# Performance work log

Hardware: AMD Instinct MI355X
Metric: run time of the kernel (lower is better)

## Reference

```python
import jax
import jax.numpy as jnp
from jax import lax
import numpy as np

D_MODEL = 1024
BATCH = 16
SEQ = 256
DEPTH = 4
DEC_BATCH = 4
DEC_SEQ = 2048
PAST_LEN = 256

GRID_W = 64
N_MIXERS = 3
N_POOL = len(range(0, DEPTH, N_MIXERS))
N_MLA = len(range(1, DEPTH, N_MIXERS))
N_NA = len(range(2, DEPTH, N_MIXERS))

POOL_WINDOWS = (2, 4, 8, 16)
POOL_GROUPS = len(POOL_WINDOWS)
POOL_GROUP_DIM = D_MODEL // POOL_GROUPS

MLA_HEADS = 8
QK_NOPE = 128
QK_ROPE = 64
V_HEAD = 128
Q_LORA = D_MODEL // 2
KV_LORA = D_MODEL // 4
MLA_WIDTH = MLA_HEADS * V_HEAD
MLA_SCALE = (QK_NOPE + QK_ROPE) ** -0.5

NA_HEADS = 16
NA_HEAD_DIM = 64
NA_WIDTH = NA_HEADS * NA_HEAD_DIM
NA_WIN_R = 8
NA_WIN_C = 16
NA_Q_COLS = 16
NA_K_COLS = 2 * NA_WIN_C
NA_SCALE = NA_HEAD_DIM ** -0.5

Q_BLOCK = 128
ROPE_BASE = 10000.0
LN_EPS = 1e-5
RMS_EPS = 1e-6
NEG_INF = -1e30
DEEPNORM_ALPHA = (2 * DEPTH) ** 0.25
DEEPNORM_BETA = (8 * DEPTH) ** -0.25


def layer_norm(x, g, b):
    xf = x.astype(jnp.float32)
    mu = jnp.mean(xf, -1, keepdims=True)
    var = jnp.mean(jnp.square(xf - mu), -1, keepdims=True)
    return ((xf - mu) * lax.rsqrt(var + LN_EPS) * g + b).astype(x.dtype)


def rms_norm(x, g):
    xf = x.astype(jnp.float32)
    return (xf * lax.rsqrt(jnp.mean(xf * xf, -1, keepdims=True) + RMS_EPS) * g).astype(x.dtype)


def adaln(cond, w, b):
    m = jax.nn.silu(cond) @ w + b
    return jnp.split(m[:, None, :], 3, axis=-1)


def axial_rope(x):
    L, dr = x.shape[1], x.shape[-1]
    nf = dr // 4
    inv = ROPE_BASE ** (-jnp.arange(nf, dtype=jnp.float32) / nf)
    t = jnp.arange(L)
    pos = jnp.stack([t // GRID_W, t % GRID_W], -1).astype(jnp.float32)
    ang = pos[:, :, None] * inv
    shape = (1, L) + (1,) * (x.ndim - 3) + (2, nf)
    cos = jnp.cos(ang).reshape(shape)
    sin = jnp.sin(ang).reshape(shape)
    xs = x.astype(jnp.float32).reshape(x.shape[:-1] + (2, 2 * nf))
    x1, x2 = jnp.split(xs, 2, axis=-1)
    out = jnp.concatenate([x1 * cos - x2 * sin, x1 * sin + x2 * cos], -1)
    return out.reshape(x.shape).astype(x.dtype)


def blocked_attention(q, k, v, scale):
    B, Lq, H, dk = q.shape
    nb = Lq // Q_BLOCK
    qb = q.reshape(B, nb, Q_BLOCK, H, dk).transpose(1, 0, 2, 3, 4)

    def one_block(qblk):
        s = jnp.einsum('bqhd,bkhd->bhqk', qblk, k).astype(jnp.float32) * scale
        p = jax.nn.softmax(s, axis=-1)
        return jnp.einsum('bhqk,bkhd->bqhd', p.astype(v.dtype), v)

    o = lax.map(one_block, qb)
    return o.transpose(1, 0, 2, 3, 4).reshape(B, Lq, H, v.shape[-1])


def pool_branch(h, w_in, w_grp, scale, w_out):
    u, z = jnp.split(h @ w_in, 2, axis=-1)
    B, L, _ = u.shape
    ug = u.reshape(B, L, POOL_GROUPS, POOL_GROUP_DIM).astype(jnp.float32)
    csum = jnp.concatenate([jnp.zeros_like(ug[:, :1]), jnp.cumsum(ug, axis=1)], axis=1)
    t = jnp.arange(L)[:, None]
    w = jnp.array(POOL_WINDOWS)[None, :]
    lo = jnp.clip(t - w // 2, 0, L)
    hi = jnp.clip(t + w - w // 2, 0, L)
    gi = jnp.arange(POOL_GROUPS)[None, :]
    win_sum = csum[:, hi, gi] - csum[:, lo, gi]
    cnt = (hi - lo).astype(jnp.float32)[None, :, :, None]
    mixed = (win_sum / cnt - ug).astype(h.dtype)
    mixed = jnp.einsum('blgc,gcd->blgd', mixed, w_grp).reshape(B, L, D_MODEL) * scale
    return (mixed * jax.nn.silu(z)) @ w_out


def mla_inputs(h, w_in, q_norm, w_uq, kv_norm):
    B, L, _ = h.shape
    cq, ckv, kr, z = jnp.split(h @ w_in, [Q_LORA, Q_LORA + KV_LORA, Q_LORA + KV_LORA + QK_ROPE], axis=-1)
    q = (rms_norm(cq, q_norm) @ w_uq).reshape(B, L, MLA_HEADS, QK_NOPE + QK_ROPE)
    return q, rms_norm(ckv, kv_norm), kr, z


def mla_keys_values(ckv, kr, w_ukv):
    B, L, _ = ckv.shape
    kv = (ckv @ w_ukv).reshape(B, L, MLA_HEADS, QK_NOPE + V_HEAD)
    k_nope, v = jnp.split(kv, [QK_NOPE], axis=-1)
    k = jnp.concatenate([k_nope, jnp.broadcast_to(kr[:, :, None, :], (B, L, MLA_HEADS, QK_ROPE))], axis=-1)
    return k, v


def mla_context(h, w_in, q_norm, w_uq, kv_norm, w_ukv, w_out):
    B, L, _ = h.shape
    q, ckv, kr, z = mla_inputs(h, w_in, q_norm, w_uq, kv_norm)
    k, v = mla_keys_values(ckv, kr, w_ukv)
    o = blocked_attention(q, k, v, MLA_SCALE)
    y = (o.reshape(B, L, MLA_WIDTH) * jax.nn.silu(z)) @ w_out
    return y, ckv, kr


def mla_latent(h, ckv_ctx, kr_ctx, w_in, q_norm, w_uq, kv_norm, w_ukv, w_out):
    B, L, _ = h.shape
    q, ckv, kr, z = mla_inputs(h, w_in, q_norm, w_uq, kv_norm)
    q = jnp.concatenate([q[..., :QK_NOPE], axial_rope(q[..., QK_NOPE:])], axis=-1)
    k_ctx, v_ctx = mla_keys_values(ckv_ctx, kr_ctx, w_ukv)
    k_lat, v_lat = mla_keys_values(ckv, axial_rope(kr), w_ukv)
    k = jnp.concatenate([k_ctx, k_lat], axis=1)
    v = jnp.concatenate([v_ctx, v_lat], axis=1)
    o = blocked_attention(q, k, v, MLA_SCALE)
    return (o.reshape(B, L, MLA_WIDTH) * jax.nn.silu(z)) @ w_out


def na_inputs(h, w_in):
    B, L, _ = h.shape
    q, k, v, z = jnp.split(h @ w_in, 4, axis=-1)
    shp = (B, L, NA_HEADS, NA_HEAD_DIM)
    return q.reshape(shp), k.reshape(shp), v.reshape(shp), z


def na_context(h, w_in, w_out):
    B, L, _ = h.shape
    q, k, v, z = na_inputs(h, w_in)
    o = blocked_attention(q, k, v, NA_SCALE)
    y = (o.reshape(B, L, NA_WIDTH) * jax.nn.silu(z)) @ w_out
    return y, k, v


def neighbourhood_attention(q, k, v, k_ctx, v_ctx, rpb):
    B, L, H, dh = q.shape
    rows = L // GRID_W
    kr = min(NA_WIN_R, rows)
    ncb = GRID_W // NA_Q_COLS
    qcols = np.arange(GRID_W).reshape(ncb, NA_Q_COLS)
    cstart = np.clip(qcols - NA_WIN_C // 2, 0, GRID_W - NA_WIN_C)
    bstart = np.clip(np.arange(ncb) * NA_Q_COLS - NA_WIN_C // 2, 0, GRID_W - NA_K_COLS)
    kcols = bstart[:, None] + np.arange(NA_K_COLS)
    col_valid = (kcols[:, None, :] >= cstart[:, :, None]) & (kcols[:, None, :] < cstart[:, :, None] + NA_WIN_C)
    dc_idx = np.clip(kcols[:, None, :] - qcols[:, :, None] + NA_WIN_C - 1, 0, 2 * NA_WIN_C - 2)
    qg = q.reshape(B, rows, GRID_W, H, dh).transpose(1, 0, 2, 3, 4)
    kg = k.reshape(B, rows, GRID_W, H, dh)
    vg = v.reshape(B, rows, GRID_W, H, dh)
    n_loc = kr * NA_K_COLS

    def row_block(args):
        r, q_r = args
        rs = jnp.clip(r - kr // 2, 0, rows - kr)
        kb = lax.dynamic_slice_in_dim(kg, rs, kr, axis=1)[:, :, kcols]
        vb = lax.dynamic_slice_in_dim(vg, rs, kr, axis=1)[:, :, kcols]
        qb = q_r.reshape(B, ncb, NA_Q_COLS, H, dh)
        s_loc = jnp.einsum('bjqhd,bajkhd->bhjqak', qb, kb).astype(jnp.float32) * NA_SCALE
        dr_idx = rs + jnp.arange(kr) - r + NA_WIN_R - 1
        bias = rpb[:, dr_idx[:, None, None, None], dc_idx[None]]
        s_loc = s_loc + bias.transpose(0, 2, 3, 1, 4)[None].astype(jnp.float32)
        s_loc = jnp.where(col_valid[None, None, :, :, None, :], s_loc, NEG_INF)
        s_loc = s_loc.reshape(B, H, ncb, NA_Q_COLS, n_loc)
        s_ctx = jnp.einsum('bjqhd,bchd->bhjqc', qb, k_ctx).astype(jnp.float32) * NA_SCALE
        p = jax.nn.softmax(jnp.concatenate([s_loc, s_ctx], axis=-1), axis=-1).astype(v.dtype)
        p_loc = p[..., :n_loc].reshape(B, H, ncb, NA_Q_COLS, kr, NA_K_COLS)
        o = jnp.einsum('bhjqak,bajkhd->bjqhd', p_loc, vb) + jnp.einsum('bhjqc,bchd->bjqhd', p[..., n_loc:], v_ctx)
        return o.reshape(B, GRID_W, H, dh)

    o = lax.map(row_block, (jnp.arange(rows), qg))
    return o.transpose(1, 0, 2, 3, 4).reshape(B, L, H * dh)


def na_latent(h, k_ctx, v_ctx, w_in, rpb, w_out):
    q, k, v, z = na_inputs(h, w_in)
    o = neighbourhood_attention(q, k, v, k_ctx, v_ctx, rpb)
    return (o * jax.nn.silu(z)) @ w_out


def setup_inputs(seed: int = 0) -> dict:
    key = jax.random.key(seed)
    ks = jax.random.split(key, 25)
    f32 = jnp.float32
    nrm = lambda k, shape, s=1.0: jax.random.normal(k, shape, f32) * s
    D = D_MODEL
    return {
        'x_prompt': nrm(ks[0], (BATCH, SEQ, D)),
        'x_sample': nrm(ks[1], (DEC_BATCH, DEC_SEQ, D)),
        'cache_mla_ckv': nrm(ks[2], (DEC_BATCH, N_MLA, PAST_LEN, KV_LORA)),
        'cache_mla_krope': nrm(ks[3], (DEC_BATCH, N_MLA, PAST_LEN, QK_ROPE)),
        'cache_na_k': nrm(ks[4], (DEC_BATCH, N_NA, PAST_LEN, NA_HEADS, NA_HEAD_DIM)),
        'cache_na_v': nrm(ks[5], (DEC_BATCH, N_NA, PAST_LEN, NA_HEADS, NA_HEAD_DIM)),
        'c': nrm(ks[6], (DEC_BATCH, D)),
        'c_ctx': nrm(ks[7], (D,)),
        'ada_w': nrm(ks[8], (DEPTH, D, 3 * D), 0.5 * D ** -0.5),
        'ada_b': nrm(ks[9], (DEPTH, 3 * D), 0.02),
        'ln_g': 1.0 + nrm(ks[10], (DEPTH, D), 0.02),
        'ln_b': nrm(ks[11], (DEPTH, D), 0.02),
        'pool_w_in': nrm(ks[12], (N_POOL, D, 2 * D), D ** -0.5),
        'pool_w_grp': nrm(ks[13], (N_POOL, POOL_GROUPS, POOL_GROUP_DIM, POOL_GROUP_DIM), POOL_GROUP_DIM ** -0.5),
        'pool_scale': 1.0 + nrm(ks[14], (N_POOL, D), 0.02),
        'pool_w_out': nrm(ks[15], (N_POOL, D, D), DEEPNORM_BETA * D ** -0.5),
        'mla_w_in': nrm(ks[16], (N_MLA, D, Q_LORA + KV_LORA + QK_ROPE + MLA_WIDTH), D ** -0.5),
        'mla_q_norm': 1.0 + nrm(ks[17], (N_MLA, Q_LORA), 0.02),
        'mla_w_uq': nrm(ks[18], (N_MLA, Q_LORA, MLA_HEADS * (QK_NOPE + QK_ROPE)), Q_LORA ** -0.5),
        'mla_kv_norm': 1.0 + nrm(ks[19], (N_MLA, KV_LORA), 0.02),
        'mla_w_ukv': nrm(ks[20], (N_MLA, KV_LORA, MLA_HEADS * (QK_NOPE + V_HEAD)), KV_LORA ** -0.5),
        'mla_w_out': nrm(ks[21], (N_MLA, MLA_WIDTH, D), DEEPNORM_BETA * MLA_WIDTH ** -0.5),
        'na_w_in': nrm(ks[22], (N_NA, D, 4 * NA_WIDTH), D ** -0.5),
        'na_rpb': nrm(ks[23], (N_NA, NA_HEADS, 2 * NA_WIN_R - 1, 2 * NA_WIN_C - 1), 0.1),
        'na_w_out': nrm(ks[24], (N_NA, NA_WIDTH, D), DEEPNORM_BETA * NA_WIDTH ** -0.5),
    }


def reference(x_prompt, x_sample, cache_mla_ckv, cache_mla_krope, cache_na_k, cache_na_v, c, c_ctx,
              ada_w, ada_b, ln_g, ln_b, pool_w_in, pool_w_grp, pool_scale, pool_w_out,
              mla_w_in, mla_q_norm, mla_w_uq, mla_kv_norm, mla_w_ukv, mla_w_out,
              na_w_in, na_rpb, na_w_out):
    yp = x_prompt
    ys = x_sample
# ... rest of the reference not shown
```

## Files before the change

kernel.hip:

```cpp
#include <hip/hip_runtime.h>
#include <hip/hip_cooperative_groups.h>
#include <stdint.h>
#include <string.h>
#include <stdio.h>
namespace cg = cooperative_groups;

#ifndef MULTI_LAUNCH
#define MULTI_LAUNCH 0
#endif

typedef __attribute__((ext_vector_type(8))) short bf16x8;
typedef __attribute__((ext_vector_type(4))) float f32x4;
typedef __attribute__((ext_vector_type(16))) float f32x16;
typedef __attribute__((ext_vector_type(4))) uint32_t u32x4;
typedef unsigned short u16;
#define DI __device__ __forceinline__
#define MFMA32(a, b, c) __builtin_amdgcn_mfma_f32_32x32x16_bf16((a), (b), (c), 0, 0, 0)
#define MFMA16(a, b, c) __builtin_amdgcn_mfma_f32_16x16x32_bf16((a), (b), (c), 0, 0, 0)

constexpr int TC = 4096, TL = 8192, T = 12288;
constexpr int KVR = 4096 + 4 * 2304;
constexpr float LOG2E = 1.4426950408889634f;
constexpr float ALPHA = 1.681792830507429f;
constexpr float MLA_QS = 0.07216878364870323f * LOG2E;
constexpr float NA_QS = 0.125f * LOG2E;
constexpr int SMEM_BYTES = 81920;
constexpr int NPHASE = 22;

constexpr size_t OUT_YS = 4194304, OUT_CKV = 12582912, OUT_KR = 13631488, OUT_NAK = 13893632, OUT_NAV = 18087936;

struct MatDesc { const float* src; u16* dst; int K, Nsrc, Ndst, tile0; };

struct Params {
  const float *x_prompt, *x_sample, *cache_ckv, *cache_kr, *cache_nak, *cache_nav, *c, *c_ctx, *ada_w, *ada_b, *ln_g, *ln_b;
  const float *pool_scale, *mla_q_norm, *mla_kv_norm, *na_rpb;
  float* out;
  float* mod;
  u16 *H, *SZ;
  u16 *Wpin, *Wgrp, *Wpout, *Wmin, *Wuq, *Wukv, *Wmout, *Wnin, *Wnout;
  u16 *U, *MIX, *PM;
  float* RAW; u16 *AO, *CQN, *CKVN, *KR, *Q, *KN, *VT;
  u16 *NQ, *NK, *NVT, *NAO;
  unsigned* bar;
  MatDesc mats[18];
  int nmat_tiles; int pad0;
};

DI float bf2f(u16 v) { return __uint_as_float(((uint32_t)v) << 16); }
typedef __attribute__((ext_vector_type(2))) float f32x2;
typedef __attribute__((ext_vector_type(2))) __bf16 bf16x2_t;
DI uint32_t pk2(float a, float b) { f32x2 v = {a, b}; return __builtin_bit_cast(uint32_t, __builtin_convertvector(v, bf16x2_t)); }
DI u16 f2bf(float x) { return (u16)(pk2(x, x) & 0xffffu); }
DI float silu(float v) { return v / (1.f + __expf(-v)); }
DI int cond_of(int t) { return t < TC ? 0 : 1 + ((t - TC) >> 11); }
DI int kvrow_of(int t) { return t < TC ? t : TC + ((t - TC) >> 11) * 2304 + 256 + ((t - TC) & 2047); }
DI int perm16(int key) { const int k = key & 15; return (key & ~15) | (k & 3) | ((k >> 1) & 4) | ((k << 1) & 8); }
DI float wave_sum(float v) {
#pragma unroll
  for (int o = 32; o >= 1; o >>= 1) v += __shfl_xor(v, o);
  return v;
}

#define XB_TMO      128
#define XB_XCNT(j)  (256  + 64 * (j))
#define XB_XSUB(j)  (1280 + 64 * (j))
#define XB_XGEN(j)  (2304 + 64 * (j))
#define XB_TOP      3328
#define XB_TOPGEN   3392
#define XCD_BAR_WORDS 3456
#define XB_SPIN_CAP (1u << 22)
#define LAS __attribute__((address_space(3)))
DI unsigned xb_ld(unsigned* p) { return __hip_atomic_load(p, __ATOMIC_RELAXED, __HIP_MEMORY_SCOPE_AGENT); }
DI unsigned xb_add(unsigned* p, unsigned v) { return __hip_atomic_fetch_add(p, v, __ATOMIC_RELAXED, __HIP_MEMORY_SCOPE_AGENT); }
DI unsigned xb_xcc_id() { return (unsigned)__builtin_amdgcn_s_getreg((3 << 11) | 20) & 0xFu; }
#define XB_SPIN(cond, bar) do { unsigned _sp = 0; while (cond) { __builtin_amdgcn_s_sleep(1); \
    if ((++_sp & 255u) == 0u) { if (xb_ld(&(bar)[XB_TMO])) break; if (_sp > XB_SPIN_CAP) { atomicAdd(&(bar)[XB_TMO], 1u); break; } } } } while (0)
struct XcdBarrier { unsigned* bar; unsigned x; unsigned nloc, nx; };
DI XcdBarrier xcd_barrier_post(unsigned* bar) {
  XcdBarrier b; b.bar = bar; b.x = xb_xcc_id(); b.nloc = 0u; b.nx = 0u;
  if (threadIdx.x == 0) (void)xb_add(&bar[XB_XCNT(b.x)], 1u);
  return b;
}
DI void xcd_barrier_complete(unsigned* bar, unsigned x, unsigned& nloc, unsigned& nx) {
  const unsigned G = gridDim.x * gridDim.y * gridDim.z;
  unsigned sum, cnt, mine, sp = 0u;
  for (;;) {
    sum = 0u; cnt = 0u; mine = 0u;
#pragma unroll
    for (unsigned j = 0; j < 16; ++j) { const unsigned c = xb_ld(&bar[XB_XCNT(j)]); sum += c; cnt += (c > 0u) ? 1u : 0u; mine = (j == x) ? c : mine; }
    if (sum == G) break;
    __builtin_amdgcn_s_sleep(1);
    if ((++sp & 255u) == 0u) { if (xb_ld(&bar[XB_TMO])) break; if (sp > XB_SPIN_CAP) { atomicAdd(&bar[XB_TMO], 1u); break; } }
  }
  nloc = mine > 0u ? mine : 1u; nx = cnt > 0u ? cnt : 1u;
}
DI void xcd_barrier(XcdBarrier& b) {
  asm volatile("s_waitcnt vmcnt(0)" ::: "memory");
  __syncthreads();
  unsigned nloc = b.nloc, nx = b.nx;
  if (threadIdx.x == 0) {
    unsigned* bar = b.bar;
    __builtin_amdgcn_s_waitcnt(0);
    if (nloc == 0u) { xcd_barrier_complete(bar, b.x, nloc, nx); }
    const unsigned old = xb_add(&bar[XB_XSUB(b.x)], 1u);
    const unsigned gen = old / nloc;
    if (old + 1u == (gen + 1u) * nloc) {
      __builtin_amdgcn_fence(__ATOMIC_RELEASE, "agent");
      asm volatile("s_waitcnt vmcnt(0)" ::: "memory");
      const unsigned og = xb_add(&bar[XB_TOP], 1u);
      const unsigned tg = og / nx;
      if (og + 1u == (tg + 1u) * nx) xb_add(&bar[XB_TOPGEN], 1u);
      else XB_SPIN(xb_ld(&bar[XB_TOPGEN]) == tg, bar);
      __builtin_amdgcn_fence(__ATOMIC_ACQUIRE, "agent");
      xb_add(&bar[XB_XGEN(b.x)], 1u);
      asm volatile("s_waitcnt vmcnt(0)" ::: "memory");
    } else {
      XB_SPIN(xb_ld(&bar[XB_XGEN(b.x)]) == gen, bar);
      __builtin_amdgcn_fence(__ATOMIC_ACQUIRE, "agent");
      asm volatile("s_waitcnt vmcnt(0)" ::: "memory");
    }
  }
  if (threadIdx.x < 64) { b.nloc = __builtin_amdgcn_readfirstlane(nloc); b.nx = __builtin_amdgcn_readfirstlane(nx); }
  __syncthreads();
}

template <int MI, class Epi>
DI void gemm_tile(const u16* __restrict__ A, int lda, const u16* __restrict__ Bt, int ldb, int K, int m0, int n0, int nout_off,
                  char* smem, const Epi& epi) {
  constexpr int BM = 64 * MI, ASTG = BM * 128, NG = 2 * MI + 4;
  const int tid = threadIdx.x, lane = tid & 63, wid = tid >> 6;
  const int wm = wid >> 1, wn = wid & 1, l31 = lane & 31, lh = lane >> 5;
  char* As = smem;
  char* Bs = smem + 2 * ASTG;
  const int srow = tid >> 3;
  const int scc = ((tid & 7) ^ ((tid >> 4) & 7)) * 8;
  const u16* ag = A + (size_t)(m0 + srow) * lda + scc;
  const u16* bg = Bt + (size_t)(n0 + srow) * ldb + scc;
  LAS char* awr = (LAS char*)(As + wid * 1024);
  LAS char* bwr = (LAS char*)(Bs + wid * 1024);
  f32x16 acc[MI][2];
#pragma unroll
  for (int i = 0; i < MI; i++)
#pragma unroll
    for (int j = 0; j < 2; j++)
#pragma unroll
      for (int r = 0; r < 16; r++) acc[i][j][r] = 0.f;
  const int nk = K >> 6;
  __syncthreads();
#pragma unroll
  for (int t = 0; t < 2; t++) {
#pragma unroll
    for (int i = 0; i < 2 * MI; i++)
      __builtin_amdgcn_global_load_lds((const void*)(ag + (size_t)(32 * i) * lda + t * 64), (LAS void*)(awr + t * ASTG + i * 4096), 16, 0, 0);
#pragma unroll
    for (int i = 0; i < 4; i++)
      __builtin_amdgcn_global_load_lds((const void*)(bg + (size_t)(32 * i) * ldb + t * 64), (LAS void*)(bwr + t * 16384 + i * 4096), 16, 0, 0);
  }
  const int sw = (l31 >> 1) & 7;
  for (int kt = 0; kt < nk; kt++) {
    const int buf = kt & 1;
    if (kt + 1 < nk) asm volatile("s_waitcnt vmcnt(%0)" :: "n"(NG) : "memory");
    else asm volatile("s_waitcnt vmcnt(0)" ::: "memory");
    __builtin_amdgcn_s_barrier();
    const char* as = As + buf * ASTG + (wm * (32 * MI) + l31) * 128;
    const char* bs = Bs + buf * 16384 + (wn * 64 + l31) * 128;
    bf16x8 fa[4][MI], fb[4][2];
#pragma unroll
    for (int ks = 0; ks < 4; ks++) {
      const int co = ((2 * ks + lh) ^ sw) << 4;
      fb[ks][0] = *(const bf16x8*)(bs + co);
      fb[ks][1] = *(const bf16x8*)(bs + 32 * 128 + co);
#pragma unroll
      for (int i = 0; i < MI; i++) fa[ks][i] = *(const bf16x8*)(as + i * 32 * 128 + co);
    }
    asm volatile("s_waitcnt lgkmcnt(0)" ::: "memory");
    __builtin_amdgcn_s_barrier();
    if (kt + 2 < nk) {
#pragma unroll
      for (int i = 0; i < 2 * MI; i++)
        __builtin_amdgcn_global_load_lds((const void*)(ag + (size_t)(32 * i) * lda + (kt + 2) * 64), (LAS void*)(awr + buf * ASTG + i * 4096), 16, 0, 0);
#pragma unroll
      for (int i = 0; i < 4; i++)
        __builtin_amdgcn_global_load_lds((const void*)(bg + (size_t)(32 * i) * ldb + (kt + 2) * 64), (LAS void*)(bwr + buf * 16384 + i * 4096), 16, 0, 0);
    }
#pragma unroll
    for (int ks = 0; ks < 4; ks++)
#pragma unroll
      for (int i = 0; i < MI; i++) {
        acc[i][0] = MFMA32(fb[ks][0], fa[ks][i], acc[i][0]);
        acc[i][1] = MFMA32(fb[ks][1], fa[ks][i], acc[i][1]);
      }
  }
#pragma unroll
  for (int i = 0; i < MI; i++)
#pragma unroll
    for (int j = 0; j < 2; j++)
      epi(m0 + wm * (32 * MI) + i * 32 + l31, nout_off + n0 + wn * 64 + j * 32, lh, acc[i][j]);
}

DI void rope_pair(float x1, float x2, int i, float pos, float& o1, float& o2) {
  const float inv = exp2f(-(float)i * (13.287712379549449f / 16.f));
  const float ang = pos * inv;
  const float c = __cosf(ang), s = __sinf(ang);
  o1 = x1 * c - x2 * s;
  o2 = x1 * s + x2 * c;
}

struct EpiPoolG1 {
  u16 *U, *SZ;
  DI void operator()(int m, int nb, int lh, const f32x16& a) const {
#pragma unroll
    for (int g = 0; g < 4; g++) {
      const int n = nb + 8 * g + 4 * lh;
      if (nb < 1024) {
        uint2 v; v.x = pk2(a[4 * g], a[4 * g + 1]); v.y = pk2(a[4 * g + 2], a[4 * g + 3]);
        *(uint2*)(U + (size_t)m * 1024 + n) = v;
      } else {
        uint2 v; v.x = pk2(silu(a[4 * g]), silu(a[4 * g + 1])); v.y = pk2(silu(a[4 * g + 2]), silu(a[4 * g + 3]));
        *(uint2*)(SZ + (size_t)m * 1024 + n - 1024) = v;
      }
    }
  }
};
struct EpiPoolG2 {
  u16* PM; const u16* SZ; const float* scale;
  DI void operator()(int m, int nb, int lh, const f32x16& a) const {
#pragma unroll
    for (int g = 0; g < 4; g++) {
      const int n = nb + 8 * g + 4 * lh;
      const uint2 z = *(const uint2*)(SZ + (size_t)m * 1024 + n);
      const float4 sc = *(const float4*)(scale + n);
      uint2 v;
      v.x = pk2(a[4 * g] * sc.x * bf2f((u16)(z.x & 0xffff)), a[4 * g + 1] * sc.y * bf2f((u16)(z.x >> 16)));
      v.y = pk2(a[4 * g + 2] * sc.z * bf2f((u16)(z.y & 0xffff)), a[4 * g + 3] * sc.w * bf2f((u16)(z.y >> 16)));
      *(uint2*)(PM + (size_t)m * 1024 + n) = v;
    }
  }
};
struct EpiG3 {
  const float *xp, *xs;
  float* out; const float* mod_layer;
  DI void operator()(int m, int nb, int lh, const f32x16& a) const {
    const float* xr = (m < TC) ? xp + (size_t)m * 1024 : xs + (size_t)(m - TC) * 1024;
    const float* gate = mod_layer + cond_of(m) * 3072 + 2048;
#pragma unroll
    for (int g = 0; g < 4; g++) {
      const int n = nb + 8 * g + 4 * lh;
      const float4 x = *(const float4*)(xr + n);
      const float4 gt = *(const float4*)(gate + n);
      float4 r;
      r.x = ALPHA * x.x + gt.x * a[4 * g]; r.y = ALPHA * x.y + gt.y * a[4 * g + 1];
      r.z = ALPHA * x.z + gt.z * a[4 * g + 2]; r.w = ALPHA * x.w + gt.w * a[4 * g + 3];
      *(float4*)(out + (size_t)m * 1024 + n) = r;
    }
  }
};
struct EpiMlaG1 {
  float* RAW; u16* KR; u16* SZ; float* st_kr;
  DI void operator()(int m, int nb, int lh, const f32x16& a) const {
    if (nb >= 1856) return;
    if (nb < 768) {
#pragma unroll
      for (int g = 0; g < 4; g++) {
        const int n = nb + 8 * g + 4 * lh;
        float4 r; r.x = a[4 * g]; r.y = a[4 * g + 1]; r.z = a[4 * g + 2]; r.w = a[4 * g + 3];
        *(float4*)(RAW + (size_t)m * 768 + n) = r;
      }
    } else if (nb < 832) {
      const int off = nb - 768;
      const bool lat = m >= TC;
      const int tt = (m - TC) & 2047;
      const float pos = (off == 0) ? (float)(tt >> 6) : (float)(tt & 63);
      const size_t kr = (size_t)kvrow_of(m) * 64 + off;
#pragma unroll
      for (int g = 0; g < 2; g++) {
        float o1[4], o2[4];
#pragma unroll
        for (int e = 0; e < 4; e++) {
          const int i = 8 * g + 4 * lh + e;
          const float x1 = a[4 * g + e], x2 = a[4 * (g + 2) + e];
          if (lat) rope_pair(x1, x2, i, pos, o1[e], o2[e]); else { o1[e] = x1; o2[e] = x2; }
        }
        const int i0 = 8 * g + 4 * lh;
        if (!lat) {
          float4 r1; r1.x = o1[0]; r1.y = o1[1]; r1.z = o1[2]; r1.w = o1[3];
          float4 r2; r2.x = o2[0]; r2.y = o2[1]; r2.z = o2[2]; r2.w = o2[3];
          *(float4*)(st_kr + (size_t)m * 64 + off + i0) = r1;
          *(float4*)(st_kr + (size_t)m * 64 + off + i0 + 16) = r2;
        }
        uint2 v1; v1.x = pk2(o1[0], o1[1]); v1.y = pk2(o1[2], o1[3]);
        uint2 v2; v2.x = pk2(o2[0], o2[1]); v2.y = pk2(o2[2], o2[3]);
        *(uint2*)(KR + kr + i0) = v1;
        *(uint2*)(KR + kr + i0 + 16) = v2;
      }
    } else {
#pragma unroll
      for (int g = 0; g < 4; g++) {
        const int n = nb + 8 * g + 4 * lh - 832;
        uint2 v; v.x = pk2(silu(a[4 * g]), silu(a[4 * g + 1])); v.y = pk2(silu(a[4 * g + 2]), silu(a[4 * g + 3]));
        *(uint2*)(SZ + (size_t)m * 1024 + n) = v;
      }
    }
  }
};
struct EpiMlaQ {
  u16* Q;
// ... 563 lines not shown
      for (int kk = 0; kk < 64; kk++) {
        const int k = kg * 64 + kk;
        const float4 wv = *(const float4*)(w + (size_t)k * 3072);
#pragma unroll
        for (int n = 0; n < 5; n++) {
          const float s = sc[n * 1024 + k];
          acc[n][0] += s * wv.x; acc[n][1] += s * wv.y; acc[n][2] += s * wv.z; acc[n][3] += s * wv.w;
        }
      }
#pragma unroll
      for (int n = 0; n < 5; n++) {
        float4 r; r.x = acc[n][0]; r.y = acc[n][1]; r.z = acc[n][2]; r.w = acc[n][3];
        *(float4*)(red + (kg * 5 + n) * 64 + c4) = r;
      }
      __syncthreads();
      for (int o = tid; o < 320; o += 256) {
        const int n = o >> 6, cc = o & 63;
        float s = 0.f;
#pragma unroll
        for (int g = 0; g < 16; g++) s += red[(g * 5 + n) * 64 + cc];
        s += p.ada_b[layer * 3072 + c0 + cc];
        p.mod[(layer * 5 + n) * 3072 + c0 + cc] = s;
      }
    }
  }
}

DI void ph_h0(const Params& p) {
  for (int idx = blockIdx.x * 256 + threadIdx.x; idx < T * 128; idx += gridDim.x * 256) {
    const int t = idx >> 7, c0 = (idx & 127) * 8;
    const float* xr = (t < TC) ? p.x_prompt + (size_t)t * 1024 : p.x_sample + (size_t)(t - TC) * 1024;
    const float* md = p.mod + cond_of(t) * 3072;
    const float4 x0 = *(const float4*)(xr + c0), x1 = *(const float4*)(xr + c0 + 4);
    const float4 sh0 = *(const float4*)(md + c0), sh1 = *(const float4*)(md + c0 + 4);
    const float4 sc0 = *(const float4*)(md + 1024 + c0), sc1 = *(const float4*)(md + 1024 + c0 + 4);
    uint4 v;
    v.x = pk2(x0.x * (1.f + sc0.x) + sh0.x, x0.y * (1.f + sc0.y) + sh0.y);
    v.y = pk2(x0.z * (1.f + sc0.z) + sh0.z, x0.w * (1.f + sc0.w) + sh0.w);
    v.z = pk2(x1.x * (1.f + sc1.x) + sh1.x, x1.y * (1.f + sc1.y) + sh1.y);
    v.w = pk2(x1.z * (1.f + sc1.z) + sh1.z, x1.w * (1.f + sc1.w) + sh1.w);
    *(uint4*)(p.H + (size_t)t * 1024 + c0) = v;
  }
}

template <class Epi>
DI void gemm_phase(const u16* A, int lda, const u16* Bt, int ldb, int K, int MT, int NT, char* smem, const Epi& epi) {
  const int ntile = MT * NT;
  for (int tile = blockIdx.x; tile < ntile; tile += gridDim.x) {
    const int nt = tile / MT, mt = tile - nt * MT;
    gemm_tile<3>(A, lda, Bt, ldb, K, mt * 192, nt * 128, 0, smem, epi);
  }
}

DI void unpack8(const u32x4& u, float* f) {
  f[0] = __uint_as_float(u[0] << 16); f[1] = __uint_as_float(u[0] & 0xffff0000u);
  f[2] = __uint_as_float(u[1] << 16); f[3] = __uint_as_float(u[1] & 0xffff0000u);
  f[4] = __uint_as_float(u[2] << 16); f[5] = __uint_as_float(u[2] & 0xffff0000u);
  f[6] = __uint_as_float(u[3] << 16); f[7] = __uint_as_float(u[3] & 0xffff0000u);
}
template <int HW>
DI void mix_item(const Params& p, int rpair) {
  const int lane = threadIdx.x & 63;
  constexpr int g = (HW == 1) ? 0 : (HW == 2) ? 1 : (HW == 4) ? 2 : 3;
  constexpr int NR = 8 + 2 * HW;
  const int c0 = (g * 32 + (lane & 31)) * 8;
  const int t0 = (rpair * 2 + (lane >> 5)) * 8;
  int s0, L, tt0;
  if (t0 < TC) { s0 = t0 & ~255; tt0 = t0 & 255; L = 256; } else { s0 = TC + ((t0 - TC) & ~2047); tt0 = (t0 - TC) & 2047; L = 2048; }
  u32x4 rows[NR];
#pragma unroll
  for (int r = 0; r < NR; r++) {
    const int tt = tt0 - HW + r;
    u32x4 v = {0u, 0u, 0u, 0u};
    if (tt >= 0 && tt < L) v = *(const u32x4*)(p.U + (size_t)(s0 + tt) * 1024 + c0);
    rows[r] = v;
  }
  float sum[8];
#pragma unroll
  for (int k = 0; k < 8; k++) sum[k] = 0.f;
#pragma unroll
  for (int r = 0; r < 2 * HW; r++) {
    float f[8]; unpack8(rows[r], f);
#pragma unroll
    for (int k = 0; k < 8; k++) sum[k] += f[k];
  }
#pragma unroll
  for (int e = 0; e < 8; e++) {
    const int tt = tt0 + e;
    const int lo = max(tt - HW, 0), hi = min(tt + HW, L);
    const float ic = 1.f / (float)(hi - lo);
    float own[8]; unpack8(rows[e + HW], own);
    u32x4 v;
    v[0] = pk2(sum[0] * ic - own[0], sum[1] * ic - own[1]);
    v[1] = pk2(sum[2] * ic - own[2], sum[3] * ic - own[3]);
    v[2] = pk2(sum[4] * ic - own[4], sum[5] * ic - own[5]);
    v[3] = pk2(sum[6] * ic - own[6], sum[7] * ic - own[7]);
    *(u32x4*)(p.MIX + (size_t)(s0 + tt) * 1024 + c0) = v;
    if (e < 7) {
      float fo[8], fi[8]; unpack8(rows[e], fo); unpack8(rows[e + 2 * HW], fi);
#pragma unroll
      for (int k = 0; k < 8; k++) sum[k] += fi[k] - fo[k];
    }
  }
}
DI void ph_mix(const Params& p) {
  const int wid = threadIdx.x >> 6;
  for (int item = blockIdx.x * 4 + wid; item < 768 * 4; item += gridDim.x * 4) {
    const int rpair = item >> 2, g = item & 3;
    if (g == 0) mix_item<1>(p, rpair);
    else if (g == 1) mix_item<2>(p, rpair);
    else if (g == 2) mix_item<4>(p, rpair);
    else mix_item<8>(p, rpair);
  }
}

DI void ph_pool_g2(const Params& p, int j, char* smem) {
  EpiPoolG2 epi{p.PM, p.SZ, p.pool_scale + j * 1024};
  for (int tile = blockIdx.x; tile < 64 * 8; tile += gridDim.x) {
    const int gn = tile / 64, mt = tile - gn * 64;
    const int g = gn >> 1, ns = gn & 1;
    gemm_tile<3>(p.MIX + g * 256, 1024, p.Wgrp + (size_t)(j * 4 + g) * 65536, 256, 256, mt * 192, ns * 128, g * 256, smem, epi);
  }
}

DI void ph_ln(const Params& p, int layer) {
  const int lane = threadIdx.x & 63, wid = threadIdx.x >> 6;
  const float* g = p.ln_g + layer * 1024;
  const float* bb = p.ln_b + layer * 1024;
  for (int row = blockIdx.x * 4 + wid; row < T; row += gridDim.x * 4) {
    float* xr = p.out + (size_t)row * 1024;
    float4 v[4];
    float s = 0.f;
#pragma unroll
    for (int i = 0; i < 4; i++) { v[i] = *(const float4*)(xr + i * 256 + lane * 4); s += v[i].x + v[i].y + v[i].z + v[i].w; }
    const float mu = wave_sum(s) * (1.f / 1024.f);
    float q = 0.f;
#pragma unroll
    for (int i = 0; i < 4; i++) {
      v[i].x -= mu; v[i].y -= mu; v[i].z -= mu; v[i].w -= mu;
      q += v[i].x * v[i].x + v[i].y * v[i].y + v[i].z * v[i].z + v[i].w * v[i].w;
    }
    const float rstd = rsqrtf(wave_sum(q) * (1.f / 1024.f) + 1e-5f);
    const float* md = p.mod + ((layer + 1) * 5 + cond_of(row)) * 3072;
#pragma unroll
    for (int i = 0; i < 4; i++) {
      const int cc = i * 256 + lane * 4;
      const float4 gg = *(const float4*)(g + cc), be = *(const float4*)(bb + cc);
      float4 y;
      y.x = v[i].x * rstd * gg.x + be.x; y.y = v[i].y * rstd * gg.y + be.y;
      y.z = v[i].z * rstd * gg.z + be.z; y.w = v[i].w * rstd * gg.w + be.w;
      *(float4*)(xr + cc) = y;
      if (layer < 3) {
        const float4 sh = *(const float4*)(md + cc), sc = *(const float4*)(md + 1024 + cc);
        uint2 h;
        h.x = pk2(y.x * (1.f + sc.x) + sh.x, y.y * (1.f + sc.y) + sh.y);
        h.y = pk2(y.z * (1.f + sc.z) + sh.z, y.w * (1.f + sc.w) + sh.w);
        *(uint2*)(p.H + (size_t)row * 1024 + cc) = h;
      }
    }
  }
}

DI void ph_mla_norm(const Params& p) {
  const int lane = threadIdx.x & 63, wid = threadIdx.x >> 6;
  for (int row = blockIdx.x * 4 + wid; row < T + 1024; row += gridDim.x * 4) {
    if (row < T) {
      const float* rr = p.RAW + (size_t)row * 768;
      const float4 a0 = *(const float4*)(rr + lane * 8), a1 = *(const float4*)(rr + lane * 8 + 4);
      const float4 k0 = *(const float4*)(rr + 512 + lane * 4);
      float s1 = a0.x * a0.x + a0.y * a0.y + a0.z * a0.z + a0.w * a0.w + a1.x * a1.x + a1.y * a1.y + a1.z * a1.z + a1.w * a1.w;
      float s2 = k0.x * k0.x + k0.y * k0.y + k0.z * k0.z + k0.w * k0.w;
      const float r1 = rsqrtf(wave_sum(s1) * (1.f / 512.f) + 1e-6f);
      const float r2 = rsqrtf(wave_sum(s2) * (1.f / 256.f) + 1e-6f);
      const float4 g0 = *(const float4*)(p.mla_q_norm + lane * 8), g1 = *(const float4*)(p.mla_q_norm + lane * 8 + 4);
      uint4 v;
      v.x = pk2(a0.x * r1 * g0.x, a0.y * r1 * g0.y); v.y = pk2(a0.z * r1 * g0.z, a0.w * r1 * g0.w);
      v.z = pk2(a1.x * r1 * g1.x, a1.y * r1 * g1.y); v.w = pk2(a1.z * r1 * g1.z, a1.w * r1 * g1.w);
      *(uint4*)(p.CQN + (size_t)row * 512 + lane * 8) = v;
      const float4 kg = *(const float4*)(p.mla_kv_norm + lane * 4);
      float4 kn; kn.x = k0.x * r2 * kg.x; kn.y = k0.y * r2 * kg.y; kn.z = k0.z * r2 * kg.z; kn.w = k0.w * r2 * kg.w;
      uint2 kv; kv.x = pk2(kn.x, kn.y); kv.y = pk2(kn.z, kn.w);
      *(uint2*)(p.CKVN + (size_t)kvrow_of(row) * 256 + lane * 4) = kv;
      if (row < TC) *(float4*)(p.out + OUT_CKV + (size_t)row * 256 + lane * 4) = kn;
    } else {
      const int cr = row - T, b = cr >> 8, pp = cr & 255;
      const size_t kvr = (size_t)TC + b * 2304 + pp;
      const float4 k0 = *(const float4*)(p.cache_ckv + (size_t)cr * 256 + lane * 4);
      uint2 kv; kv.x = pk2(k0.x, k0.y); kv.y = pk2(k0.z, k0.w);
      *(uint2*)(p.CKVN + kvr * 256 + lane * 4) = kv;
      p.KR[kvr * 64 + lane] = f2bf(p.cache_kr[(size_t)cr * 64 + lane]);
    }
  }
}

DI void ph_mla_g2(const Params& p, char* smem) {
  EpiMlaQ eq{p.Q};
  EpiMlaKV ekv{p.KN, p.VT};
  const int n1 = 64 * 12, n2 = 104 * 16;
  for (int tile = blockIdx.x; tile < n1 + n2; tile += gridDim.x) {
    if (tile < n1) {
      const int nt = tile / 64, mt = tile - nt * 64;
      gemm_tile<3>(p.CQN, 512, p.Wuq, 512, 512, mt * 192, nt * 128, 0, smem, eq);
    } else {
      const int t2 = tile - n1;
      const int nt = t2 / 104, mt = t2 - nt * 104;
      gemm_tile<2>(p.CKVN, 256, p.Wukv, 256, 256, mt * 128, nt * 128, 0, smem, ekv);
    }
  }
}

// ... 33 lines not shown
      u16* vtb = p.NVT + (size_t)16 * 1024 * 256 + (size_t)b * (1024 * 2304);
      float vv[4][16];
#pragma unroll
      for (int i = 0; i < 16; i++) {
        const size_t src = ((size_t)(b * 256 + p0 + i)) * 1024 + c4;
        const float4 k = *(const float4*)(p.cache_nak + src);
        uint2 kv; kv.x = pk2(k.x, k.y); kv.y = pk2(k.z, k.w);
        *(uint2*)(p.NK + (kvb + p0 + i) * 1024 + c4) = kv;
        const float4 v = *(const float4*)(p.cache_nav + src);
        vv[0][i] = v.x; vv[1][i] = v.y; vv[2][i] = v.z; vv[3][i] = v.w;
      }
#pragma unroll
      for (int e = 0; e < 4; e++) {
        uint4 w0, w1;
        w0.x = pk2(vv[e][0], vv[e][1]); w0.y = pk2(vv[e][2], vv[e][3]); w0.z = pk2(vv[e][4], vv[e][5]); w0.w = pk2(vv[e][6], vv[e][7]);
        w1.x = pk2(vv[e][8], vv[e][9]); w1.y = pk2(vv[e][10], vv[e][11]); w1.z = pk2(vv[e][12], vv[e][13]); w1.w = pk2(vv[e][14], vv[e][15]);
        u16* dp = vtb + (size_t)(c4 + e) * 2304 + p0;
        *(uint4*)dp = w0; *(uint4*)(dp + 8) = w1;
      }
    }
  }
}

DI void ph_na_attn(const Params& p, char* smem) {
  const int wid = threadIdx.x >> 6, l31 = threadIdx.x & 31;
  for (int u = blockIdx.x; u < 1024 + 512; u += gridDim.x) {
    if (u < 1024) {
      const int xcd = u & 7, slot = u >> 3;
      const int pair = xcd * 8 + (slot >> 4), rpair = slot & 15;
      attn_na_block(p, smem, pair >> 4, pair & 15, rpair);
    } else {
      const int v = u - 1024;
      const int b = v >> 5, h = (v >> 1) & 15, qb = v & 1;
      const int t = b * 256 + qb * 128 + wid * 32 + l31;
      attn_dense_block<4, 0, 2>(smem, p.NQ + (size_t)t * 1024 + h * 64, p.NK + (size_t)(b * 256) * 1024 + h * 64, 1024, nullptr,
                               p.NVT + (size_t)b * (1024 * 256) + (size_t)h * 64 * 256, 256, 256,
                               p.SZ + (size_t)t * 1024 + h * 64, p.NAO + (size_t)t * 1024 + h * 64);
    }
  }
}

template <int ph>
DI void run_phase(const Params& p, char* smem) {
  if constexpr (ph == 0) ph_prep(p, smem);
  else if constexpr (ph == 1) ph_h0(p);
  else if constexpr (ph == 2 || ph == 17) {
    constexpr int j = (ph == 2) ? 0 : 1;
    EpiPoolG1 e{p.U, p.SZ};
    gemm_phase(p.H, 1024, p.Wpin + (size_t)j * 2048 * 1024, 1024, 1024, 64, 16, smem, e);
  }
  else if constexpr (ph == 3 || ph == 18) ph_mix(p);
  else if constexpr (ph == 4 || ph == 19) ph_pool_g2(p, (ph == 4) ? 0 : 1, smem);
  else if constexpr (ph == 5) {
    EpiG3 e{p.x_prompt, p.x_sample, p.out, p.mod};
    gemm_phase(p.PM, 1024, p.Wpout, 1024, 1024, 64, 8, smem, e);
  }
  else if constexpr (ph == 20) {
    EpiG3 e{p.out, p.out + OUT_YS, p.out, p.mod + 3 * 5 * 3072};
    gemm_phase(p.PM, 1024, p.Wpout + (size_t)1024 * 1024, 1024, 1024, 64, 8, smem, e);
  }
  else if constexpr (ph == 6) ph_ln(p, 0);
  else if constexpr (ph == 21) ph_ln(p, 3);
  else if constexpr (ph == 7) {
    EpiMlaG1 e{p.RAW, p.KR, p.SZ, p.out + OUT_KR};
    gemm_phase(p.H, 1024, p.Wmin, 1024, 1024, 64, 15, smem, e);
  }
  else if constexpr (ph == 8) ph_mla_norm(p);
  else if constexpr (ph == 9) ph_mla_g2(p, smem);
  else if constexpr (ph == 10) ph_mla_attn(p, smem);
  else if constexpr (ph == 11) {
    EpiG3 e{p.out, p.out + OUT_YS, p.out, p.mod + 1 * 5 * 3072};
    gemm_phase(p.AO, 1024, p.Wmout, 1024, 1024, 64, 8, smem, e);
  }
  else if constexpr (ph == 12) ph_ln(p, 1);
  else if constexpr (ph == 13) ph_na_g1(p, smem);
  else if constexpr (ph == 14) ph_na_attn(p, smem);
  else if constexpr (ph == 15) {
    EpiG3 e{p.out, p.out + OUT_YS, p.out, p.mod + 2 * 5 * 3072};
    gemm_phase(p.NAO, 1024, p.Wnout, 1024, 1024, 64, 8, smem, e);
  }
  else if constexpr (ph == 16) ph_ln(p, 2);
}

#define RUN_PH(n) if (ph_lo <= (n) && (n) < ph_hi) { run_phase<n>(p, smem); if ((n) + 1 < ph_hi) xcd_barrier(xb); }

__global__ void __launch_bounds__(256, 2) mega(Params p, int ph_lo, int ph_hi) {
  __shared__ __attribute__((aligned(16))) char smem[SMEM_BYTES];
  if (ph_lo < 0) { cg::this_grid().sync(); return; }
  const bool multi = (ph_hi - ph_lo) > 1;
  XcdBarrier xb; xb.bar = p.bar; xb.x = 0; xb.nloc = 0u; xb.nx = 0u;
  if (multi) xb = xcd_barrier_post(p.bar);
  RUN_PH(0) RUN_PH(1) RUN_PH(2) RUN_PH(3) RUN_PH(4) RUN_PH(5) RUN_PH(6) RUN_PH(7) RUN_PH(8) RUN_PH(9) RUN_PH(10)
  RUN_PH(11) RUN_PH(12) RUN_PH(13) RUN_PH(14) RUN_PH(15) RUN_PH(16) RUN_PH(17) RUN_PH(18) RUN_PH(19) RUN_PH(20) RUN_PH(21)
}

extern "C" void kernel_launch(void* const* d_in, const int* in_sizes, int n_in, void* d_out, int out_size, void* d_ws, size_t ws_size,
                              hipStream_t stream) {
  Params p;
  memset(&p, 0, sizeof(p));
  const float* const* in = (const float* const*)d_in;
  p.x_prompt = in[0]; p.x_sample = in[1]; p.cache_ckv = in[2]; p.cache_kr = in[3]; p.cache_nak = in[4]; p.cache_nav = in[5];
  p.c = in[6]; p.c_ctx = in[7]; p.ada_w = in[8]; p.ada_b = in[9]; p.ln_g = in[10]; p.ln_b = in[11];
  const float* pool_w_in = in[12]; const float* pool_w_grp = in[13]; p.pool_scale = in[14]; const float* pool_w_out = in[15];
  const float* mla_w_in = in[16]; p.mla_q_norm = in[17]; const float* mla_w_uq = in[18]; p.mla_kv_norm = in[19];
  const float* mla_w_ukv = in[20]; const float* mla_w_out = in[21]; const float* na_w_in = in[22]; p.na_rpb = in[23];
  const float* na_w_out = in[24];
  p.out = (float*)d_out;

  char* ws = (char*)d_ws;
  size_t off = 0;
  auto take = [&](size_t bytes) { char* r = ws + off; off += (bytes + 255) & ~(size_t)255; return r; };
  p.bar = (unsigned*)take(XCD_BAR_WORDS * 4);
  p.mod = (float*)take((size_t)4 * 5 * 3072 * 4);
  p.Wpin = (u16*)take((size_t)2 * 2048 * 1024 * 2);
  p.Wgrp = (u16*)take((size_t)8 * 65536 * 2);
  p.Wpout = (u16*)take((size_t)2 * 1024 * 1024 * 2);
  p.Wmin = (u16*)take((size_t)1920 * 1024 * 2);
  p.Wuq = (u16*)take((size_t)1536 * 512 * 2);
  p.Wukv = (u16*)take((size_t)2048 * 256 * 2);
  p.Wmout = (u16*)take((size_t)1024 * 1024 * 2);
  p.Wnin = (u16*)take((size_t)4096 * 1024 * 2);
  p.Wnout = (u16*)take((size_t)1024 * 1024 * 2);
  p.H = (u16*)take((size_t)T * 1024 * 2);
  p.SZ = (u16*)take((size_t)T * 1024 * 2);
  const size_t arena0 = off;
  p.U = (u16*)take((size_t)T * 1024 * 2);
  p.MIX = (u16*)take((size_t)T * 1024 * 2);
  p.PM = (u16*)take((size_t)T * 1024 * 2);
  off = arena0;
  p.RAW = (float*)take((size_t)T * 768 * 4);
  p.AO = (u16*)p.RAW;
  p.CQN = (u16*)take((size_t)T * 512 * 2);
  p.CKVN = (u16*)take((size_t)KVR * 256 * 2);
  p.KR = (u16*)take((size_t)KVR * 64 * 2);
  p.Q = (u16*)take((size_t)T * 1536 * 2);
  p.KN = (u16*)take((size_t)KVR * 1024 * 2);
  p.VT = (u16*)take((size_t)KVR * 1024 * 2);
  off = arena0;
  p.NQ = (u16*)take((size_t)T * 1024 * 2);
  p.NK = (u16*)take((size_t)KVR * 1024 * 2);
  p.NVT = (u16*)take((size_t)KVR * 1024 * 2);
  p.NAO = (u16*)take((size_t)T * 1024 * 2);

  int nm = 0, tiles = 0;
  auto add = [&](const float* src, u16* dst, int K, int Nsrc, int Ndst) {
    p.mats[nm].src = src; p.mats[nm].dst = dst; p.mats[nm].K = K; p.mats[nm].Nsrc = Nsrc; p.mats[nm].Ndst = Ndst; p.mats[nm].tile0 = tiles;
    tiles += (K / 64) * (Ndst / 64); nm++;
  };
  for (int j = 0; j < 2; j++) add(pool_w_in + (size_t)j * 1024 * 2048, p.Wpin + (size_t)j * 2048 * 1024, 1024, 2048, 2048);
  for (int j = 0; j < 8; j++) add(pool_w_grp + (size_t)j * 65536, p.Wgrp + (size_t)j * 65536, 256, 256, 256);
  for (int j = 0; j < 2; j++) add(pool_w_out + (size_t)j * 1024 * 1024, p.Wpout + (size_t)j * 1024 * 1024, 1024, 1024, 1024);
  add(mla_w_in, p.Wmin, 1024, 1856, 1920);
  add(mla_w_uq, p.Wuq, 512, 1536, 1536);
  add(mla_w_ukv, p.Wukv, 256, 2048, 2048);
  add(mla_w_out, p.Wmout, 1024, 1024, 1024);
  add(na_w_in, p.Wnin, 1024, 4096, 4096);
  add(na_w_out, p.Wnout, 1024, 1024, 1024);
  p.nmat_tiles = tiles;

  (void)hipMemsetAsync(p.bar, 0, XCD_BAR_WORDS * 4, stream);
#if MULTI_LAUNCH
  for (int ph = 0; ph < NPHASE; ph++) hipLaunchKernelGGL(mega, dim3(512), dim3(256), 0, stream, p, ph, ph + 1);
#else
  static int grid_blocks = 0;
  if (!grid_blocks) {
    int dev = 0, cus = 0, per_cu = 0;
    hipGetDevice(&dev);
    hipDeviceGetAttribute(&cus, hipDeviceAttributeMultiprocessorCount, dev);
    hipOccupancyMaxActiveBlocksPerMultiprocessor(&per_cu, mega, 256, 0);
    if (per_cu > 2) per_cu = 2;
    if (per_cu < 1) per_cu = 1;
    grid_blocks = cus * per_cu;
  }
  int lo = 0, hi = NPHASE;
  void* args[] = {&p, &lo, &hi};
  hipError_t e = hipLaunchCooperativeKernel((void*)mega, dim3(grid_blocks), dim3(256), args, 0, stream);
  if (e != hipSuccess) fprintf(stderr, "cooperative launch failed: %s (grid %d)\n", hipGetErrorString(e), grid_blocks);
// ... 3 lines not shown
```

Baseline: 1.158 ms.

## Move residual add into LayerNorm and stage output-GEMM epilogue through LDS

After: 1.097 ms. 5.2% less time.

```diff
diff --git a/kernel.hip b/kernel.hip
--- a/kernel.hip
+++ b/kernel.hip
@@ -36,7 +36,7 @@
   const float *pool_scale, *mla_q_norm, *mla_kv_norm, *na_rpb;
   float* out;
   float* mod;
-  u16 *H, *SZ;
+  u16 *H, *SZ, *GO;
   u16 *Wpin, *Wgrp, *Wpout, *Wmin, *Wuq, *Wukv, *Wmout, *Wnin, *Wnout;
   u16 *U, *MIX, *PM;
   float* RAW; u16 *AO, *CQN, *CKVN, *KR, *Q, *KN, *VT;
@@ -124,7 +124,7 @@
   __syncthreads();
 }
 
-template <int MI, class Epi>
+template <int MI, class Epi, bool STAGED = false>
 DI void gemm_tile(const u16* __restrict__ A, int lda, const u16* __restrict__ Bt, int ldb, int K, int m0, int n0, int nout_off,
                   char* smem, const Epi& epi) {
   constexpr int BM = 64 * MI, ASTG = BM * 128, NG = 2 * MI + 4;
@@ -191,11 +191,35 @@
         acc[i][1] = MFMA32(fb[ks][1], fa[ks][i], acc[i][1]);
       }
   }
-#pragma unroll
-  for (int i = 0; i < MI; i++)
-#pragma unroll
-    for (int j = 0; j < 2; j++)
-      epi(m0 + wm * (32 * MI) + i * 32 + l31, nout_off + n0 + wn * 64 + j * 32, lh, acc[i][j]);
+  if constexpr (STAGED) {
+    float* stg = (float*)(smem + wid * 8704);
+#pragma unroll
+    for (int i = 0; i < MI; i++) {
+#pragma unroll
+      for (int j = 0; j < 2; j++)
+#pragma unroll
+        for (int g = 0; g < 4; g++) {
+          float4 v; v.x = acc[i][j][4 * g]; v.y = acc[i][j][4 * g + 1]; v.z = acc[i][j][4 * g + 2]; v.w = acc[i][j][4 * g + 3];
+          *(float4*)(stg + l31 * 68 + j * 32 + 8 * g + 4 * lh) = v;
+        }
+      asm volatile("s_waitcnt lgkmcnt(0)" ::: "memory");
+      __builtin_amdgcn_wave_barrier();
+#pragma unroll
+      for (int it = 0; it < 8; it++) {
+        const int row = it * 4 + (lane >> 4), col = (lane & 15) * 4;
+        const float4 v = *(const float4*)(stg + row * 68 + col);
+        epi.row4(m0 + wm * (32 * MI) + i * 32 + row, nout_off + n0 + wn * 64 + col, v);
+      }
+      asm volatile("s_waitcnt lgkmcnt(0)" ::: "memory");
+      __builtin_amdgcn_wave_barrier();
+    }
+  } else {
+#pragma unroll
+    for (int i = 0; i < MI; i++)
+#pragma unroll
+      for (int j = 0; j < 2; j++)
+        epi(m0 + wm * (32 * MI) + i * 32 + l31, nout_off + n0 + wn * 64 + j * 32, lh, acc[i][j]);
+  }
 }
 
 DI void rope_pair(float x1, float x2, int i, float pos, float& o1, float& o2) {
@@ -238,20 +262,20 @@
   }
 };
 struct EpiG3 {
-  const float *xp, *xs;
-  float* out; const float* mod_layer;
+  u16* GO; const float* mod_layer;
+  DI void row4(int m, int n, const float4& a) const {
+    const float4 gt = *(const float4*)(mod_layer + cond_of(m) * 3072 + 2048 + n);
+    uint2 v; v.x = pk2(gt.x * a.x, gt.y * a.y); v.y = pk2(gt.z * a.z, gt.w * a.w);
+    *(uint2*)(GO + (size_t)m * 1024 + n) = v;
+  }
   DI void operator()(int m, int nb, int lh, const f32x16& a) const {
-    const float* xr = (m < TC) ? xp + (size_t)m * 1024 : xs + (size_t)(m - TC) * 1024;
     const float* gate = mod_layer + cond_of(m) * 3072 + 2048;
 #pragma unroll
     for (int g = 0; g < 4; g++) {
       const int n = nb + 8 * g + 4 * lh;
-      const float4 x = *(const float4*)(xr + n);
       const float4 gt = *(const float4*)(gate + n);
-      float4 r;
-      r.x = ALPHA * x.x + gt.x * a[4 * g]; r.y = ALPHA * x.y + gt.y * a[4 * g + 1];
-      r.z = ALPHA * x.z + gt.z * a[4 * g + 2]; r.w = ALPHA * x.w + gt.w * a[4 * g + 3];
-      *(float4*)(out + (size_t)m * 1024 + n) = r;
+      uint2 v; v.x = pk2(gt.x * a[4 * g], gt.y * a[4 * g + 1]); v.y = pk2(gt.z * a[4 * g + 2], gt.w * a[4 * g + 3]);
+      *(uint2*)(GO + (size_t)m * 1024 + n) = v;
     }
   }
 };
@@ -921,6 +945,15 @@
   }
 }
 
+template <class Epi>
+DI void gemm_phase_st(const u16* A, int lda, const u16* Bt, int ldb, int K, int MT, int NT, char* smem, const Epi& epi) {
+  const int ntile = MT * NT;
+  for (int tile = blockIdx.x; tile < ntile; tile += gridDim.x) {
+    const int nt = tile / MT, mt = tile - nt * MT;
+    gemm_tile<3, Epi, true>(A, lda, Bt, ldb, K, mt * 192, nt * 128, 0, smem, epi);
+  }
+}
+
 DI void unpack8(const u32x4& u, float* f) {
   f[0] = __uint_as_float(u[0] << 16); f[1] = __uint_as_float(u[0] & 0xffff0000u);
   f[2] = __uint_as_float(u[1] << 16); f[3] = __uint_as_float(u[1] & 0xffff0000u);
@@ -996,35 +1029,61 @@
   const int lane = threadIdx.x & 63, wid = threadIdx.x >> 6;
   const float* g = p.ln_g + layer * 1024;
   const float* bb = p.ln_b + layer * 1024;
-  for (int row = blockIdx.x * 4 + wid; row < T; row += gridDim.x * 4) {
-    float* xr = p.out + (size_t)row * 1024;
-    float4 v[4];
-    float s = 0.f;
-#pragma unroll
-    for (int i = 0; i < 4; i++) { v[i] = *(const float4*)(xr + i * 256 + lane * 4); s += v[i].x + v[i].y + v[i].z + v[i].w; }
-    const float mu = wave_sum(s) * (1.f / 1024.f);
-    float q = 0.f;
+  const int nw = gridDim.x * 4;
+  for (int row0 = blockIdx.x * 4 + wid; row0 < T; row0 += 2 * nw) {
+    const int row1 = row0 + nw;
+    const bool has1 = row1 < T;
+    const int r1 = has1 ? row1 : row0;
+    float* xr0 = p.out + (size_t)row0 * 1024;
+    float* xr1 = p.out + (size_t)r1 * 1024;
+    const float* xi0 = (layer > 0) ? xr0 : ((row0 < TC) ? p.x_prompt + (size_t)row0 * 1024 : p.x_sample + (size_t)(row0 - TC) * 1024);
+    const float* xi1 = (layer > 0) ? xr1 : ((r1 < TC) ? p.x_prompt + (size_t)r1 * 1024 : p.x_sample + (size_t)(r1 - TC) * 1024);
+    float4 v0[4], v1[4];
 #pragma unroll
     for (int i = 0; i < 4; i++) {
-      v[i].x -= mu; v[i].y -= mu; v[i].z -= mu; v[i].w -= mu;
-      q += v[i].x * v[i].x + v[i].y * v[i].y + v[i].z * v[i].z + v[i].w * v[i].w;
-    }
-    const float rstd = rsqrtf(wave_sum(q) * (1.f / 1024.f) + 1e-5f);
-    const float* md = p.mod + ((layer + 1) * 5 + cond_of(row)) * 3072;
+      v0[i] = *(const float4*)(xi0 + i * 256 + lane * 4); v1[i] = *(const float4*)(xi1 + i * 256 + lane * 4);
+      const uint2 g0 = *(const uint2*)(p.GO + (size_t)row0 * 1024 + i * 256 + lane * 4);
+      const uint2 g1 = *(const uint2*)(p.GO + (size_t)r1 * 1024 + i * 256 + lane * 4);
+      v0[i].x = ALPHA * v0[i].x + bf2f((u16)(g0.x & 0xffff)); v0[i].y = ALPHA * v0[i].y + bf2f((u16)(g0.x >> 16));
+      v0[i].z = ALPHA * v0[i].z + bf2f((u16)(g0.y & 0xffff)); v0[i].w = ALPHA * v0[i].w + bf2f((u16)(g0.y >> 16));
+      v1[i].x = ALPHA * v1[i].x + bf2f((u16)(g1.x & 0xffff)); v1[i].y = ALPHA * v1[i].y + bf2f((u16)(g1.x >> 16));
+      v1[i].z = ALPHA * v1[i].z + bf2f((u16)(g1.y & 0xffff)); v1[i].w = ALPHA * v1[i].w + bf2f((u16)(g1.y >> 16));
+    }
+    float s0 = 0.f, s1 = 0.f;
+#pragma unroll
+    for (int i = 0; i < 4; i++) { s0 += v0[i].x + v0[i].y + v0[i].z + v0[i].w; s1 += v1[i].x + v1[i].y + v1[i].z + v1[i].w; }
+    const float mu0 = wave_sum(s0) * (1.f / 1024.f), mu1 = wave_sum(s1) * (1.f / 1024.f);
+    float q0 = 0.f, q1 = 0.f;
+#pragma unroll
+    for (int i = 0; i < 4; i++) {
+      v0[i].x -= mu0; v0[i].y -= mu0; v0[i].z -= mu0; v0[i].w -= mu0;
+      v1[i].x -= mu1; v1[i].y -= mu1; v1[i].z -= mu1; v1[i].w -= mu1;
+      q0 += v0[i].x * v0[i].x + v0[i].y * v0[i].y + v0[i].z * v0[i].z + v0[i].w * v0[i].w;
+      q1 += v1[i].x * v1[i].x + v1[i].y * v1[i].y + v1[i].z * v1[i].z + v1[i].w * v1[i].w;
+    }
+    const float rs0 = rsqrtf(wave_sum(q0) * (1.f / 1024.f) + 1e-5f);
+    const float rs1 = rsqrtf(wave_sum(q1) * (1.f / 1024.f) + 1e-5f);
+    const float* md0 = p.mod + ((layer + 1) * 5 + cond_of(row0)) * 3072;
+    const float* md1 = p.mod + ((layer + 1) * 5 + cond_of(has1 ? row1 : row0)) * 3072;
 #pragma unroll
     for (int i = 0; i < 4; i++) {
       const int cc = i * 256 + lane * 4;
       const float4 gg = *(const float4*)(g + cc), be = *(const float4*)(bb + cc);
-      float4 y;
-      y.x = v[i].x * rstd * gg.x + be.x; y.y = v[i].y * rstd * gg.y + be.y;
-      y.z = v[i].z * rstd * gg.z + be.z; y.w = v[i].w * rstd * gg.w + be.w;
-      *(float4*)(xr + cc) = y;
+      float4 y0, y1;
+      y0.x = v0[i].x * rs0 * gg.x + be.x; y0.y = v0[i].y * rs0 * gg.y + be.y; y0.z = v0[i].z * rs0 * gg.z + be.z; y0.w = v0[i].w * rs0 * gg.w + be.w;
+      y1.x = v1[i].x * rs1 * gg.x + be.x; y1.y = v1[i].y * rs1 * gg.y + be.y; y1.z = v1[i].z * rs1 * gg.z + be.z; y1.w = v1[i].w * rs1 * gg.w + be.w;
+      *(float4*)(xr0 + cc) = y0;
+      if (has1) *(float4*)(xr1 + cc) = y1;
       if (layer < 3) {
-        const float4 sh = *(const float4*)(md + cc), sc = *(const float4*)(md + 1024 + cc);
-        uint2 h;
-        h.x = pk2(y.x * (1.f + sc.x) + sh.x, y.y * (1.f + sc.y) + sh.y);
-        h.y = pk2(y.z * (1.f + sc.z) + sh.z, y.w * (1.f + sc.w) + sh.w);
-        *(uint2*)(p.H + (size_t)row * 1024 + cc) = h;
+        const float4 sh0 = *(const float4*)(md0 + cc), sc0 = *(const float4*)(md0 + 1024 + cc);
+        const float4 sh1 = *(const float4*)(md1 + cc), sc1 = *(const float4*)(md1 + 1024 + cc);
+        uint2 h0, h1;
+        h0.x = pk2(y0.x * (1.f + sc0.x) + sh0.x, y0.y * (1.f + sc0.y) + sh0.y);
+        h0.y = pk2(y0.z * (1.f + sc0.z) + sh0.z, y0.w * (1.f + sc0.w) + sh0.w);
+        h1.x = pk2(y1.x * (1.f + sc1.x) + sh1.x, y1.y * (1.f + sc1.y) + sh1.y);
+        h1.y = pk2(y1.z * (1.f + sc1.z) + sh1.z, y1.w * (1.f + sc1.w) + sh1.w);
+        *(uint2*)(p.H + (size_t)row0 * 1024 + cc) = h0;
+        if (has1) *(uint2*)(p.H + (size_t)row1 * 1024 + cc) = h1;
       }
     }
   }
@@ -1164,12 +1223,12 @@
   else if constexpr (ph == 3 || ph == 18) ph_mix(p);
   else if constexpr (ph == 4 || ph == 19) ph_pool_g2(p, (ph == 4) ? 0 : 1, smem);
   else if constexpr (ph == 5) {
-    EpiG3 e{p.x_prompt, p.x_sample, p.out, p.mod};
-    gemm_phase(p.PM, 1024, p.Wpout, 1024, 1024, 64, 8, smem, e);
+    EpiG3 e{p.GO, p.mod};
+    gemm_phase_st(p.PM, 1024, p.Wpout, 1024, 1024, 64, 8, smem, e);
   }
   else if constexpr (ph == 20) {
-    EpiG3 e{p.out, p.out + OUT_YS, p.out, p.mod + 3 * 5 * 3072};
-    gemm_phase(p.PM, 1024, p.Wpout + (size_t)1024 * 1024, 1024, 1024, 64, 8, smem, e);
+    EpiG3 e{p.GO, p.mod + 3 * 5 * 3072};
+    gemm_phase_st(p.PM, 1024, p.Wpout + (size_t)1024 * 1024, 1024, 1024, 64, 8, smem, e);
   }
   else if constexpr (ph == 6) ph_ln(p, 0);
   else if constexpr (ph == 21) ph_ln(p, 3);
@@ -1181,15 +1240,15 @@
   else if constexpr (ph == 9) ph_mla_g2(p, smem);
   else if constexpr (ph == 10) ph_mla_attn(p, smem);
   else if constexpr (ph == 11) {
-    EpiG3 e{p.out, p.out + OUT_YS, p.out, p.mod + 1 * 5 * 3072};
-    gemm_phase(p.AO, 1024, p.Wmout, 1024, 1024, 64, 8, smem, e);
+    EpiG3 e{p.GO, p.mod + 1 * 5 * 3072};
+    gemm_phase_st(p.AO, 1024, p.Wmout, 1024, 1024, 64, 8, smem, e);
   }
   else if constexpr (ph == 12) ph_ln(p, 1);
   else if constexpr (ph == 13) ph_na_g1(p, smem);
   else if constexpr (ph == 14) ph_na_attn(p, smem);
   else if constexpr (ph == 15) {
-    EpiG3 e{p.out, p.out + OUT_YS, p.out, p.mod + 2 * 5 * 3072};
-    gemm_phase(p.NAO, 1024, p.Wnout, 1024, 1024, 64, 8, smem, e);
+    EpiG3 e{p.GO, p.mod + 2 * 5 * 3072};
+    gemm_phase_st(p.NAO, 1024, p.Wnout, 1024, 1024, 64, 8, smem, e);
   }
   else if constexpr (ph == 16) ph_ln(p, 2);
 }
@@ -1235,6 +1294,7 @@
   p.Wnout = (u16*)take((size_t)1024 * 1024 * 2);
   p.H = (u16*)take((size_t)T * 1024 * 2);
   p.SZ = (u16*)take((size_t)T * 1024 * 2);
+  p.GO = (u16*)take((size_t)T * 1024 * 2);
   const size_t arena0 = off;
   p.U = (u16*)take((size_t)T * 1024 * 2);
   p.MIX = (u16*)take((size_t)T * 1024 * 2);
```
